# Kernel tuning notes

Hardware: AMD Instinct MI355X
Metric: run time of the kernel (lower is better)

## Reference

```python
import math
import jax
import jax.numpy as jnp
from jax import lax

D_MODEL = 1024
BATCH = 16
SEQ = 4096
DEPTH = 1
DEC_BATCH = 16
DEC_SEQ = 2048

N_META = 16
D_FF = 2816
EPS = 1e-6
H_A = 8
DH_A = 64
DV_A = 2 * DH_A
Q_BLOCK = 128
N_BUCKETS = 32
MAX_DISTANCE = 128
H_R = 16
N_R = 64
C_R = H_R * N_R
R_W = 64
R_A = 64
R_G = 128
LNX_EPS = 64e-5
ATT_QK = H_A * 2 * DH_A
ATT_V = H_A * DV_A
ATT_COLS = 2 * ATT_QK + ATT_V
RW_SIZES = (C_R, C_R, C_R, R_W, R_W, R_A, R_A, R_G)
RW_COLS = sum(RW_SIZES)
GATE_COLS = 2 * D_MODEL
N_IN = ATT_COLS + RW_COLS + GATE_COLS


def _split(x, sizes):
    cuts, acc = [], 0
    for s in sizes[:-1]:
        acc += s
        cuts.append(acc)
    return jnp.split(x, cuts, axis=-1)


def _rmsnorm(x, g):
    xf = x.astype(jnp.float32)
    y = xf * lax.rsqrt(jnp.mean(xf * xf, axis=-1, keepdims=True) + EPS)
    return (y * g.astype(jnp.float32)).astype(x.dtype)


def _swiglu(x, w_gate, w_up, w_down):
    return (jax.nn.silu(x @ w_gate) * (x @ w_up)) @ w_down


def _rel_bucket(rel):
    nb = N_BUCKETS // 2
    max_exact = nb // 2
    n = jnp.abs(rel)
    nf = jnp.maximum(n, 1).astype(jnp.float32)
    large = max_exact + (jnp.log(nf / max_exact) / math.log(MAX_DISTANCE / max_exact) * (nb - max_exact)).astype(jnp.int32)
    large = jnp.minimum(large, nb - 1)
    return (rel > 0).astype(jnp.int32) * nb + jnp.where(n < max_exact, n, large)


def _diff_attention(q, k, v, lam, rel_bias):
    B, L = q.shape[0], q.shape[1]
    n_blk = -(-L // Q_BLOCK)
    Lp = n_blk * Q_BLOCK
    qb = jnp.pad(q, ((0, 0), (0, Lp - L), (0, 0), (0, 0), (0, 0)))
    qb = jnp.moveaxis(qb.reshape(B, n_blk, Q_BLOCK, H_A, 2, DH_A), 1, 0)
    k1, k2 = k[..., 0, :], k[..., 1, :]
    k_pos = jnp.arange(L, dtype=jnp.int32)
    scale = DH_A ** -0.5
    table = rel_bias.astype(jnp.float32)

    def block(args):
        q_blk, start = args
        q_pos = start + jnp.arange(Q_BLOCK, dtype=jnp.int32)
        bias = jnp.transpose(table[_rel_bucket(k_pos[None, :] - q_pos[:, None])], (2, 0, 1))
        s1 = jnp.einsum('bqhd,bkhd->bhqk', q_blk[..., 0, :], k1) * scale + bias
        s2 = jnp.einsum('bqhd,bkhd->bhqk', q_blk[..., 1, :], k2) * scale + bias
        p = jax.nn.softmax(s1, axis=-1) - lam * jax.nn.softmax(s2, axis=-1)
        return jnp.einsum('bhqk,bkhd->bqhd', p, v)

    starts = jnp.arange(n_blk, dtype=jnp.int32) * Q_BLOCK
    out = lax.map(block, (qb, starts))
    return jnp.moveaxis(out, 0, 1).reshape(B, Lp, H_A, DV_A)[:, :L]


def _diff_attn_branch(p, l, P):
    B, L = p.shape[0], p.shape[1]
    q, k, v = _split(p.astype(jnp.float32), (ATT_QK, ATT_QK, ATT_V))
    q = q.reshape(B, L, H_A, 2, DH_A)
    k = k.reshape(B, L, H_A, 2, DH_A)
    v = v.reshape(B, L, H_A, DV_A)
    lam_init = 0.8 - 0.6 * math.exp(-0.3 * l)
    lam = (jnp.exp(jnp.sum(P['attn_lambda_q1'][l].astype(jnp.float32) * P['attn_lambda_k1'][l]))
           - jnp.exp(jnp.sum(P['attn_lambda_q2'][l].astype(jnp.float32) * P['attn_lambda_k2'][l])) + lam_init)
    o = _diff_attention(q, k, v, lam, P['rel_bias'])
    o = _rmsnorm(o, P['attn_subln'][l]) * (1.0 - lam_init)
    return o.reshape(B, L, ATT_V) @ P['w_attn_branch'][l]


def _centred_shift_mix(p, mu_prev, mu_next):
    prev = jnp.pad(p, ((0, 0), (1, 0), (0, 0)))[:, :-1]
    nxt = jnp.pad(p, ((0, 0), (0, 1), (0, 0)))[:, 1:]
    return p + mu_prev * (prev - p) + mu_next * (nxt - p)


def _wkv7_scan(r, w, k, v, a, b, reverse):
    def step(S, inp):
        r_t, w_t, k_t, v_t, a_t, b_t = inp
        sa = jnp.einsum('bhvk,bhk->bhv', S, a_t)
        S = S * w_t[:, :, None, :] + sa[..., None] * b_t[:, :, None, :] + v_t[..., None] * k_t[:, :, None, :]
        return S, jnp.einsum('bhvk,bhk->bhv', S, r_t)

    xs = tuple(jnp.moveaxis(t, 1, 0) for t in (r, w, k, v, a, b))
    S0 = jnp.zeros((r.shape[0], H_R, N_R, N_R), jnp.float32)
    _, ys = lax.scan(step, S0, xs, reverse=reverse)
    return jnp.moveaxis(ys, 0, 1)


def _rwkv7_direction(rh, vh, k, kk, wd, ad, w0, w2, a0, a2, k_a, r_k, reverse):
    B, L = k.shape[0], k.shape[1]
    logw = -jax.nn.softplus(-(w0 + jnp.tanh(wd) @ w2)) - 0.5
    decay = jnp.exp(-jnp.exp(logw)).reshape(B, L, H_R, N_R)
    a = jax.nn.sigmoid(a0 + ad @ a2)
    kd = (k * (1.0 + (a - 1.0) * k_a)).reshape(B, L, H_R, N_R)
    ah = a.reshape(B, L, H_R, N_R)
    y = _wkv7_scan(rh, decay, kd, vh, -kk, kk * ah, reverse)
    bonus = jnp.sum(rh * kd * r_k, axis=-1, keepdims=True) * vh
    return y, bonus


def _rwkv7_branch(p, l, P):
    B, L = p.shape[0], p.shape[1]
    p = _centred_shift_mix(p.astype(jnp.float32), P['rw_mu_prev'][l], P['rw_mu_next'][l])
    r, k, v, wd_f, wd_b, ad_f, ad_b, gd = _split(p, RW_SIZES)
    g = jax.nn.sigmoid(gd) @ P['rw_g2'][l]
    kk = (k * P['rw_k_k'][l]).reshape(B, L, H_R, N_R)
    kk = kk / jnp.maximum(jnp.sqrt(jnp.sum(kk * kk, axis=-1, keepdims=True)), 1e-12)
    rh = r.reshape(B, L, H_R, N_R)
    vh = v.reshape(B, L, H_R, N_R)
    y_f, bonus_f = _rwkv7_direction(rh, vh, k, kk, wd_f, ad_f, P['rw_w0'][l, 0], P['rw_w2'][l, 0],
                                    P['rw_a0'][l, 0], P['rw_a2'][l, 0], P['rw_k_a'][l], P['rw_r_k'][l], False)
    y_b, bonus_b = _rwkv7_direction(rh, vh, k, kk, wd_b, ad_b, P['rw_w0'][l, 1], P['rw_w2'][l, 1],
                                    P['rw_a0'][l, 1], P['rw_a2'][l, 1], P['rw_k_a'][l], P['rw_r_k'][l], True)
    y = y_f + y_b
    mu = jnp.mean(y, axis=-1, keepdims=True)
    var = jnp.mean(jnp.square(y - mu), axis=-1, keepdims=True)
    y = ((y - mu) * lax.rsqrt(var + LNX_EPS)).reshape(B, L, C_R) * P['rw_lnx_w'][l] + P['rw_lnx_b'][l]
    y = y + (bonus_f + bonus_b).reshape(B, L, C_R)
    return (y * g) @ P['w_rw_branch'][l]


def _layer(x, l, P):
    dt = x.dtype
    h = x + (0.5 * _swiglu(_rmsnorm(x, P['ffn1_norm'][l]), P['ffn1_w_gate'][l], P['ffn1_w_up'][l], P['ffn1_w_down'][l])).astype(dt)
    u = _rmsnorm(h, P['mix_norm'][l])
    p_att, p_rw, p_gate = _split(u @ P['w_in'][l], (ATT_COLS, RW_COLS, GATE_COLS))
    y_att = _diff_attn_branch(p_att, l, P)
    y_rw = _rwkv7_branch(p_rw, l, P)
    g_att, g_rw = jnp.split(jax.nn.sigmoid(p_gate.astype(jnp.float32)), 2, axis=-1)
    merged = g_att * y_att + g_rw * y_rw
    h = h + (merged @ P['w_out'][l]).astype(dt)
    h = h + (0.5 * _swiglu(_rmsnorm(h, P['ffn2_norm'][l]), P['ffn2_w_gate'][l], P['ffn2_w_up'][l], P['ffn2_w_down'][l])).astype(dt)
    return h


def _encode(x, P):
    B = x.shape[0]
    meta = jnp.broadcast_to(P['meta_tokens'].astype(x.dtype)[None], (B, N_META, D_MODEL))
    h = jnp.concatenate([meta, x], axis=1)
    for l in range(DEPTH):
        h = _layer(h, l, P)
    return _rmsnorm(h, P['final_norm'])[:, N_META:]


def setup_inputs(seed: int = 0) -> dict:
    key = jax.random.key(seed)
    ks = iter(jax.random.split(key, 48))
    f32 = jnp.float32

    def nrm(shape, scale):
        return jax.random.normal(next(ks), shape, f32) * scale

    def gain(shape):
        return 1.0 + nrm(shape, 0.02)

    def unif(shape, lo, hi):
        return jax.random.uniform(next(ks), shape, f32, lo, hi)

    return {
        'x_prompt': nrm((BATCH, SEQ, D_MODEL), 1.0),
        'x_sample': nrm((DEC_BATCH, DEC_SEQ, D_MODEL), 1.0),
        'meta_tokens': nrm((N_META, D_MODEL), 1.0),
        'rel_bias': nrm((N_BUCKETS, H_A), 0.5),
        'ffn1_norm': gain((DEPTH, D_MODEL)),
        'ffn1_w_gate': nrm((DEPTH, D_MODEL, D_FF), D_MODEL ** -0.5),
        'ffn1_w_up': nrm((DEPTH, D_MODEL, D_FF), D_MODEL ** -0.5),
        'ffn1_w_down': nrm((DEPTH, D_FF, D_MODEL), D_FF ** -0.5),
        'mix_norm': gain((DEPTH, D_MODEL)),
        'w_in': nrm((DEPTH, D_MODEL, N_IN), D_MODEL ** -0.5),
        'attn_lambda_q1': nrm((DEPTH, DH_A), 0.1),
        'attn_lambda_k1': nrm((DEPTH, DH_A), 0.1),
        'attn_lambda_q2': nrm((DEPTH, DH_A), 0.1),
        'attn_lambda_k2': nrm((DEPTH, DH_A), 0.1),
        'attn_subln': gain((DEPTH, DV_A)),
        'w_attn_branch': nrm((DEPTH, ATT_V, D_MODEL), ATT_V ** -0.5),
        'rw_mu_prev': unif((DEPTH, RW_COLS), 0.0, 0.5),
        'rw_mu_next': unif((DEPTH, RW_COLS), 0.0, 0.5),
        'rw_w0': unif((DEPTH, 2, C_R), -6.0, -1.0),
        'rw_w2': nrm((DEPTH, 2, R_W, C_R), 0.5 * R_W ** -0.5),
        'rw_a0': nrm((DEPTH, 2, C_R), 0.5),
        'rw_a2': nrm((DEPTH, 2, R_A, C_R), 0.5 * R_A ** -0.5),
        'rw_g2': nrm((DEPTH, R_G, C_R), R_G ** -0.5),
        'rw_k_k': 0.85 + nrm((DEPTH, C_R), 0.02),
        'rw_k_a': gain((DEPTH, C_R)),
        'rw_r_k': nrm((DEPTH, H_R, N_R), 0.1),
        'rw_lnx_w': gain((DEPTH, C_R)),
        'rw_lnx_b': nrm((DEPTH, C_R), 0.02),
        'w_rw_branch': nrm((DEPTH, C_R, D_MODEL), C_R ** -0.5),
# ... rest of the reference not shown
```

## Files before the change

### kernel.hip

```cpp
#include <hip/hip_runtime.h>
#include <hip/hip_cooperative_groups.h>
#include <stdint.h>
#include <string.h>
#include <stdio.h>
namespace cg = cooperative_groups;

typedef unsigned short u16;
typedef short bf16x8 __attribute__((ext_vector_type(8)));
typedef float f32x16 __attribute__((ext_vector_type(16)));
typedef float f32x4 __attribute__((ext_vector_type(4)));
typedef float f32x2 __attribute__((ext_vector_type(2)));
typedef unsigned u32x4 __attribute__((ext_vector_type(4)));
typedef unsigned u32x2 __attribute__((ext_vector_type(2)));
typedef __bf16 bf16x2_t __attribute__((ext_vector_type(2)));
typedef _Float16 f16x2_t __attribute__((ext_vector_type(2)));

#define NIN 8576
#define FFD 2816
#define EPSN 1e-6f
#define LOG2E 1.4426950408889634f
#define NGROUPS 6
#define PH_PER_G 13
#define NMETA_PH 4
#define NPHASES (1 + NMETA_PH + NGROUPS * PH_PER_G)
// ... 362 lines not shown
  int par = 0;
  if (c.tid == 0) bw[2] = atomicAdd(myctr, 1);
  asm volatile("s_waitcnt vmcnt(0) lgkmcnt(0)" ::: "memory");
  __builtin_amdgcn_s_barrier();
  int off = bw[2];
  int tm = 0, tn = 0;
  if (off < tcnt) { decode(off, tm, tn); g_tile(c, A, lda, M, tm * 128, W, K, tn * 128); g_prologue(c, nk); }
  while (off < tcnt) {
    f32x16 acc[2][2];
    zero_acc(acc);
    g_main(acc, c, nk, lds);
    const int ctm = tm, ctn = tn;
    par ^= 1;
    if (c.tid == 0) bw[2 + par] = atomicAdd(myctr, 1);
    asm volatile("s_waitcnt lgkmcnt(0)" ::: "memory");
    __builtin_amdgcn_s_barrier();
    off = bw[2 + par];
    if (off < tcnt) { decode(off, tm, tn); g_tile(c, A, lda, M, tm * 128, W, K, tn * 128); g_prologue(c, nk); }
    epi(acc, ctn * 128 + (wave & 1) * 64, ctm * 128 + (wave >> 1) * 64);
  }
}

__device__ __forceinline__ void epi_swiglu(const f32x16 (&acc)[2][2], int nbase, int tbase, int M, const float* ss, u16* ACT) {
  const int lane = ltid() & 63, l32 = lane & 31, h = lane >> 5;
  const int cb = (nbase >> 6) * 32;
#pragma unroll
  for (int tb = 0; tb < 2; ++tb) {
    const int tok = tbase + tb * 32 + l32;
    if (tok < M) {
      const float rs = rsqrtf(ss[tok] * (1.f / 1024.f) + EPSN);
      u16* dst = ACT + (size_t)tok * FFD + cb + 4 * h;
#pragma unroll
      for (int i = 0; i < 4; ++i) {
        float o[4];
#pragma unroll
        for (int j = 0; j < 4; ++j) {
          const float g = acc[0][tb][4 * i + j] * rs, u = acc[1][tb][4 * i + j] * rs;
          o[j] = g * sigm(g) * u;
        }
        *(u32x2*)(dst + 8 * i) = (u32x2){pk_bf16(o[0], o[1]), pk_bf16(o[2], o[3])};
      }
    }
  }
}

template <int MODE>
__device__ __forceinline__ void epi_resid(const f32x16 (&acc)[2][2], int nbase, int tbase, CP& p, const Grp& G) {
  const int lane = ltid() & 63, l32 = lane & 31, h = lane >> 5;
  const float scale = MODE == 1 ? 1.f : 0.5f;
  float* ssout = MODE == 0 ? p.ss1 : (MODE == 1 ? p.ss2 : p.ss3);
#pragma unroll
  for (int tb = 0; tb < 2; ++tb) {
    const int tok = tbase + tb * 32 + l32;
    const bool valid = tok < G.Mx;
    float sq = 0.f;
    if (valid) {
      float* hp = p.H + (size_t)tok * 1024;
      u16* hb = p.HB + (size_t)tok * 1024;
      const float* rp = G.x + (size_t)tok * 1024;
#pragma unroll
      for (int nb = 0; nb < 2; ++nb)
#pragma unroll
        for (int i = 0; i < 4; ++i) {
          const int n = nbase + nb * 32 + 8 * i + 4 * h;
          f32x4 r;
          if (MODE == 0) r = *(const f32x4*)(rp + n);
          else { const u32x2 rb = *(const u32x2*)(hb + n); r = (f32x4){bf_lo(rb.x), bf_hi(rb.x), bf_lo(rb.y), bf_hi(rb.y)}; }
          f32x4 v;
          v.x = r.x + scale * acc[nb][tb][4 * i + 0];
          v.y = r.y + scale * acc[nb][tb][4 * i + 1];
          v.z = r.z + scale * acc[nb][tb][4 * i + 2];
          v.w = r.w + scale * acc[nb][tb][4 * i + 3];
          sq += v.x * v.x + v.y * v.y + v.z * v.z + v.w * v.w;
          if (MODE == 2) *(f32x4*)(hp + n) = v;
          else *(u32x2*)(hb + n) = (u32x2){pk_bf16(v.x, v.y), pk_bf16(v.z, v.w)};
        }
    }
    sq += __shfl_xor(sq, 32);
    if (valid && h == 0) atomicAdd(ssout + tok, sq);
  }
}

__device__ void phase_mix(CP& p, const Grp& G) {
  const int total = G.M * 432;
  for (int idx = blockIdx.x * 256 + ltid(); idx < total; idx += gridDim.x * 256) {
    const int row = idx / 432, ch = idx - row * 432;
    int s, t;
    if (row < G.Mx) { s = row >> G.lgS; t = 16 + (row & (G.S - 1)); } else { s = (row - G.Mx) >> 4; t = (row - G.Mx) & 15; }
    const int col = ch * 8;
    const u16* pc = p.P + (size_t)row * NIN + 3072 + col;
    const u32x4 c = *(const u32x4*)pc;
    u32x4 pv = {0, 0, 0, 0}, nx = {0, 0, 0, 0};
    if (t > 0) pv = *(const u32x4*)(p.P + (size_t)rowof(G, s, t - 1) * NIN + 3072 + col);
    if (t < G.L - 1) nx = *(const u32x4*)(p.P + (size_t)rowof(G, s, t + 1) * NIN + 3072 + col);
    const f32x4 mp0 = *(const f32x4*)(p.mu_prev + col), mp1 = *(const f32x4*)(p.mu_prev + col + 4);
    const f32x4 mn0 = *(const f32x4*)(p.mu_next + col), mn1 = *(const f32x4*)(p.mu_next + col + 4);
    float o[8];
#pragma unroll
    for (int e = 0; e < 4; ++e) {
      const float c0 = bf_lo(c[e]), c1 = bf_hi(c[e]);
      const float mpa = e < 2 ? mp0[2 * e] : mp1[2 * e - 4], mpb = e < 2 ? mp0[2 * e + 1] : mp1[2 * e - 3];
      const float mna = e < 2 ? mn0[2 * e] : mn1[2 * e - 4], mnb = e < 2 ? mn0[2 * e + 1] : mn1[2 * e - 3];
      o[2 * e] = c0 + mpa * (bf_lo(pv[e]) - c0) + mna * (bf_lo(nx[e]) - c0);
      o[2 * e + 1] = c1 + mpb * (bf_hi(pv[e]) - c1) + mnb * (bf_hi(nx[e]) - c1);
    }
    if (col < 3072) {
      const int sec = col >> 10, ci = col & 1023, head = ci >> 6, c0 = ci & 63;
      const size_t ro = ((size_t)row * 16 + head) * 192 + sec * 64 + c0;
      const u32x4 pk = (u32x4){pk_f16(o[0], o[1]), pk_f16(o[2], o[3]), pk_f16(o[4], o[5]), pk_f16(o[6], o[7])};
      *(u32x4*)(p.RKV + ro) = pk;
      if (sec == 1) { *(u32x4*)(p.DIR0 + ro) = pk; *(u32x4*)(p.DIR1 + ro) = pk; }
    } else {
      const int fc = col - 3072;
      if (fc < 128) {
#pragma unroll
        for (int e = 0; e < 8; ++e) o[e] = 1.f - 2.f / (1.f + __expf(2.f * o[e]));
      } else if (fc >= 256) {
#pragma unroll
        for (int e = 0; e < 8; ++e) o[e] = sigm(o[e]);
      }
      *(u32x4*)(p.F + (size_t)row * 384 + fc) = (u32x4){pk_bf16(o[0], o[1]), pk_bf16(o[2], o[3]), pk_bf16(o[4], o[5]), pk_bf16(o[6], o[7])};
    }
  }
}

__device__ __forceinline__ void epi_decay(const f32x16 (&acc)[2][2], int nbase, int tbase, int M, const float* w0, u16* DIR) {
  const int lane = ltid() & 63, l32 = lane & 31, h = lane >> 5;
  const int head = nbase >> 6;
#pragma unroll
  for (int tb = 0; tb < 2; ++tb) {
    const int tok = tbase + tb * 32 + l32;
    if (tok < M) {
      u16* dst = DIR + ((size_t)tok * 16 + head) * 192;
#pragma unroll
      for (int nb = 0; nb < 2; ++nb)
#pragma unroll
        for (int i = 0; i < 4; ++i) {
          const int c = nb * 32 + 8 * i + 4 * h;
          const f32x4 w = *(const f32x4*)(w0 + nbase + c);
          float o[4];
#pragma unroll
          for (int j = 0; j < 4; ++j) o[j] = 0.6065306597126334f * sigm(w[j] + acc[nb][tb][4 * i + j]);
          *(u32x2*)(dst + c) = (u32x2){pk_f16(o[0], o[1]), pk_f16(o[2], o[3])};
        }
    }
  }
}

__device__ __forceinline__ void epi_adir(const f32x16 (&acc)[2][2], int nbase, int tbase, int M, CP& p, int dir) {
  const int lane = ltid() & 63, l32 = lane & 31, h = lane >> 5;
  const int head = nbase >> 6;
  u16* DIR = dir ? p.DIR1 : p.DIR0;
  const float* a0 = p.rw_a0 + dir * 1024;
#pragma unroll
  for (int tb = 0; tb < 2; ++tb) {
    const int tok = tbase + tb * 32 + l32;
    const bool valid = tok < M;
    const int tk = valid ? tok : M - 1;
    const size_t rec = ((size_t)tk * 16 + head) * 192;
    float nsq = 0.f;
#pragma unroll
    for (int nb = 0; nb < 2; ++nb)
#pragma unroll
      for (int i = 0; i < 4; ++i) {
        const int c = nb * 32 + 8 * i + 4 * h;
        const u32x2 kr = *(const u32x2*)(DIR + rec + 64 + c);
        const f32x4 kkw = *(const f32x4*)(p.k_k + nbase + c);
        const float q0 = h_lo(kr.x) * kkw[0], q1 = h_hi(kr.x) * kkw[1], q2 = h_lo(kr.y) * kkw[2], q3 = h_hi(kr.y) * kkw[3];
        nsq += q0 * q0 + q1 * q1 + q2 * q2 + q3 * q3;
      }
    nsq += __shfl_xor(nsq, 32);
    const float inv = 1.f / fmaxf(sqrtf(nsq), 1e-12f);
    if (valid) {
#pragma unroll
      for (int nb = 0; nb < 2; ++nb)
#pragma unroll
        for (int i = 0; i < 4; ++i) {
          const int c = nb * 32 + 8 * i + 4 * h;
          const u32x2 kr = *(const u32x2*)(DIR + rec + 64 + c);
          const float kv[4] = {h_lo(kr.x), h_hi(kr.x), h_lo(kr.y), h_hi(kr.y)};
          const f32x4 kkw = *(const f32x4*)(p.k_k + nbase + c);
          const f32x4 kaw = *(const f32x4*)(p.k_a + nbase + c);
          const f32x4 a0v = *(const f32x4*)(a0 + nbase + c);
          float kk[4], kd[4], bp[4];
#pragma unroll
          for (int j = 0; j < 4; ++j) {
            const float k = kv[j];
            kk[j] = k * kkw[j] * inv;
            const float aa = sigm(a0v[j] + acc[nb][tb][4 * i + j]);
            kd[j] = k * (1.f + (aa - 1.f) * kaw[j]);
            bp[j] = -kk[j] * aa;
          }
          if (dir == 0) *(u32x2*)(p.RKV + rec + 64 + c) = (u32x2){pk_f16(kk[0], kk[1]), pk_f16(kk[2], kk[3])};
          *(u32x2*)(DIR + rec + 64 + c) = (u32x2){pk_f16(kd[0], kd[1]), pk_f16(kd[2], kd[3])};
          *(u32x2*)(DIR + rec + 128 + c) = (u32x2){pk_f16(bp[0], bp[1]), pk_f16(bp[2], bp[3])};
        }
    }
  }
}

template <int LPR>
__device__ void scan_task(CP& p, const Grp& G, int task, char* lds) {
  constexpr int KPL = 64 / LPR, RPB = 256 / LPR, NSPLIT = 64 / RPB;
  const int part = task % NSPLIT, t1 = task / NSPLIT;
  const int dir = t1 & 1, head = (t1 >> 1) & 15, s = t1 >> 5;
  float* buf = (float*)lds;
  const u16* rkv = p.RKV;
  const u16* dr = dir ? p.DIR1 : p.DIR0;
  u16* Y = dir ? p.Y1 : p.Y0;
  const int tid = ltid();
  const int row = part * RPB + tid / LPR, kc = tid % LPR;
  const int L = G.L, nch = L >> 4;
  u32x4 pre[3];
  auto issue = [&](int c) {
#pragma unroll
    for (int i = 0; i < 3; ++i) {
      const int id = tid + 256 * i, st = id / 48, ci = id - st * 48;
      const int n = c * 16 + st, t = dir ? L - 1 - n : n;
      const size_t rec = ((size_t)rowof(G, s, t) * 16 + head) * 192;
      const u16* src = ci < 24 ? rkv + rec + ci * 8 : dr + rec + (ci - 24) * 8;
      pre[i] = *(const u32x4*)src;
    }
  };
  auto commit = [&](int b) {
#pragma unroll
    for (int i = 0; i < 3; ++i) {
      const int id = tid + 256 * i, st = id / 48, ci = id - st * 48;
      const int sec = ci >> 3;
      const int base = sec >= 3 ? (sec - 1) * 64 : (sec == 0 ? 64 : (sec == 1 ? 0 : 320));
      float f[8];
#pragma unroll
      for (int e = 0; e < 4; ++e) { f[2 * e] = h_lo(pre[i][e]); f[2 * e + 1] = h_hi(pre[i][e]); }
      if (sec == 3) {
#pragma unroll
        for (int e = 0; e < 8; ++e) f[e] = __expf(-f[e]);
      }
      float* d = buf + b * 6144 + st * 384 + base + (ci & 7) * 8;
      *(f32x4*)d = (f32x4){f[0], f[1], f[2], f[3]};
      *(f32x4*)(d + 4) = (f32x4){f[4], f[5], f[6], f[7]};
    }
  };
  float S[KPL];
#pragma unroll
  for (int i = 0; i < KPL; ++i) S[i] = 0.f;
  __syncthreads();
  issue(0);
  commit(0);
  __syncthreads();
  __builtin_amdgcn_s_setprio(3);
  for (int c = 0; c < nch; ++c) {
    if (c + 1 < nch) issue(c + 1);
    const float* b = buf + (c & 1) * 6144;
#pragma unroll 1
    for (int g0 = 0; g0 < 16; g0 += LPR) {
      float ykeep = 0.f;
#pragma unroll 2
      for (int j = 0; j < LPR; ++j) {
        const int st = g0 + j;
        const float* q = b + st * 384 + kc * KPL;
        f32x4 kk[KPL / 4], rr[KPL / 4], ww[KPL / 4], dd[KPL / 4], bb[KPL / 4];
#pragma unroll
        for (int jj = 0; jj < KPL / 4; ++jj) {
          kk[jj] = *(const f32x4*)(q + 4 * jj);
          rr[jj] = *(const f32x4*)(q + 64 + 4 * jj);
          ww[jj] = *(const f32x4*)(q + 128 + 4 * jj);
          dd[jj] = *(const f32x4*)(q + 192 + 4 * jj);
          bb[jj] = *(const f32x4*)(q + 256 + 4 * jj);
        }
        const float vv = b[st * 384 + 320 + row];
        float sa0 = 0.f, sa1 = 0.f;
#pragma unroll
        for (int jj = 0; jj < KPL / 4; ++jj) {
          sa0 += S[4 * jj] * kk[jj][0]; sa1 += S[4 * jj + 1] * kk[jj][1];
          sa0 += S[4 * jj + 2] * kk[jj][2]; sa1 += S[4 * jj + 3] * kk[jj][3];
        }
        float sa = sa0 + sa1;
        sa = LPR == 8 ? reduce8(sa) : reduce4(sa);
        float y0 = 0.f, y1 = 0.f;
#pragma unroll
        for (int jj = 0; jj < KPL / 4; ++jj)
#pragma unroll
          for (int e = 0; e < 4; ++e) {
            const float sn = S[4 * jj + e] * ww[jj][e] + (sa * bb[jj][e] + vv * dd[jj][e]);
            S[4 * jj + e] = sn;
            if (e & 1) y1 += sn * rr[jj][e]; else y0 += sn * rr[jj][e];
          }
        float y = y0 + y1;
        y = LPR == 8 ? reduce8(y) : reduce4(y);
        ykeep = (kc == j) ? y : ykeep;
      }
      const int n = c * 16 + g0 + kc, t = dir ? L - 1 - n : n;
      Y[(size_t)rowof(G, s, t) * 1024 + head * 64 + row] = bf16_1(ykeep);
    }
    if (c + 1 < nch) commit((c + 1) & 1);
    __syncthreads();
  }
  __builtin_amdgcn_s_setprio(0);
}

__device__ void attn_tile(CP& p, const Grp& G, int s, int hd, int qb, char* lds, float lam) {
  const int tid = ltid(), lane = tid & 63, wave = tid >> 6, l32 = lane & 31, h = lane >> 5;
  const int L = G.L, Lp = (G.L + 31) & ~31;
  const u16* Pb = p.P;
  float* lutl = (float*)(lds + 36864);
  char* qfl = lds + 38912 + tid * 16;
  __syncthreads();
  for (int i = tid; i < 511; i += 256) lutl[i] = p.lut[hd * 512 + i];
  const int q = 16 + qb * 128 + wave * 32 + l32;
  const int qc = s * G.S + (q - 16);
  const int qw0 = 16 + qb * 128 + wave * 32;
  u16* odst = p.O + (size_t)qc * 1024 + hd * 128;
  const int kkey = tid >> 3, kch = (tid & 7) ^ ((kkey >> 1) & 7);
  const u16* vsrc[2];
#pragma unroll
  for (int i = 0; i < 2; ++i) {
    const int c = tid + 256 * i, dv = c >> 2, c4 = (c & 3) ^ ((dv >> 2) & 3);
    vsrc[i] = p.VT + ((size_t)(s * 1024 + hd * 128 + dv) * Lp) + c4 * 8;
  }
  const unsigned lds0 = __builtin_amdgcn_readfirstlane((unsigned)(uintptr_t)(LAS char*)lds + wave * 1024);
  const int ntile = (L + 31) >> 5;
#pragma unroll 1
  for (int br = 0; br < 2; ++br) {
#pragma unroll
    for (int ks = 0; ks < 4; ++ks) {
      const u32x4 raw = *(const u32x4*)(Pb + (size_t)qc * NIN + hd * 128 + br * 64 + ks * 16 + h * 8);
      u32x4 sc;
#pragma unroll
      for (int e = 0; e < 4; ++e) sc[e] = pk_bf16(bf_lo(raw[e]) * 0.125f, bf_hi(raw[e]) * 0.125f);
      *(u32x4*)(qfl + ks * 4096) = sc;
    }
    const u16* kp = Pb + 1024 + hd * 128 + br * 64 + kch * 8;
    auto stage = [&](int kt) {
      const int kt0 = kt * 32;
      const unsigned sb = lds0 + (kt % 3) * 12288;
      int kr = kt0 + kkey; kr = kr < L ? kr : L - 1;
      glds16(kp + (size_t)rowof(G, s, kr) * NIN, sb);
      glds16(vsrc[0] + kt0, sb + 4096);
      glds16(vsrc[1] + kt0, sb + 8192);
    };
    f32x16 O[4];
#pragma unroll
    for (int mb = 0; mb < 4; ++mb)
#pragma unroll
      for (int r = 0; r < 16; ++r) O[mb][r] = 0.f;
    float mrun = -1e30f, lrun = 0.f;
    asm volatile("s_waitcnt vmcnt(0) lgkmcnt(0)" ::: "memory");
    __builtin_amdgcn_s_barrier();
    stage(0);
    if (ntile > 1) stage(1);
    const float cneg = lutl[0], cpos = lutl[510];
    for (int kt = 0; kt < ntile; ++kt) {
      const int kt0 = kt * 32;
      if (kt + 1 < ntile) asm volatile("s_waitcnt vmcnt(3)" ::: "memory");
      else asm volatile("s_waitcnt vmcnt(0)" ::: "memory");
      __builtin_amdgcn_s_barrier();
      if (kt + 2 < ntile) stage(kt + 2);
      const char* st = lds + (kt % 3) * 12288;
      f32x16 sacc;
#pragma unroll
      for (int r = 0; r < 16; ++r) sacc[r] = 0.f;
#pragma unroll
      for (int ks = 0; ks < 4; ++ks) {
        const bf16x8 kf = *(const bf16x8*)(st + l32 * 128 + (((ks * 2 + h) ^ ((l32 >> 1) & 7)) << 4));
        const bf16x8 qv = *(const bf16x8*)(qfl + ks * 4096);
        sacc = __builtin_amdgcn_mfma_f32_32x32x16_bf16(kf, qv, sacc, 0, 0, 0);
      }
      const bool farneg = (kt0 + 31) <= (qw0 - 128);
      const bool farpos = kt0 >= (qw0 + 31 + 128);
      float ps = 0.f, alpha;
      if ((farneg || farpos) && (kt0 + 32 <= L)) {
        const float cv = farneg ? cneg : cpos;
        float mx = fmaxf(fmaxf(sacc[0], sacc[1]), sacc[2]);
#pragma unroll
        for (int r = 3; r < 15; r += 2) mx = fmaxf(fmaxf(mx, sacc[r]), sacc[r + 1]);
        mx = fmaxf(mx, sacc[15]);
        mx = fmaxf(mx, __shfl_xor(mx, 32));
        const float mnew = fmaxf(mrun, mx * LOG2E + cv);
        alpha = __builtin_amdgcn_exp2f(mrun - mnew);
        mrun = mnew;
        const float sh = cv - mnew;
#pragma unroll
        for (int r = 0; r < 16; ++r) { sacc[r] = __builtin_amdgcn_exp2f(sacc[r] * LOG2E + sh); ps += sacc[r]; }
      } else {
        float mx = -1e30f;
        if (farneg || farpos) {
          const float cv = farneg ? cneg : cpos;
#pragma unroll
          for (int r = 0; r < 16; ++r) { sacc[r] = sacc[r] * LOG2E + cv; }
        } else {
#pragma unroll
          for (int r = 0; r < 16; ++r) {
            const int key = kt0 + 8 * (r >> 2) + 4 * h + (r & 3);
            int d = key - q + 255;
            d = d < 0 ? 0 : (d > 510 ? 510 : d);
            sacc[r] = sacc[r] * LOG2E + lutl[d];
          }
        }
        if (kt0 + 32 > L) {
#pragma unroll
          for (int r = 0; r < 16; ++r) {
            const int key = kt0 + 8 * (r >> 2) + 4 * h + (r & 3);
            if (key >= L) sacc[r] = -INFINITY;
          }
        }
#pragma unroll
        for (int r = 0; r < 16; ++r) mx = fmaxf(mx, sacc[r]);
        mx = fmaxf(mx, __shfl_xor(mx, 32));
        const float mnew = fmaxf(mrun, mx);
        alpha = __builtin_amdgcn_exp2f(mrun - mnew);
        mrun = mnew;
#pragma unroll
        for (int r = 0; r < 16; ++r) { sacc[r] = __builtin_amdgcn_exp2f(sacc[r] - mnew); ps += sacc[r]; }
      }
      lrun = lrun * alpha + ps;
      if (__any(alpha != 1.f)) {
#pragma unroll
        for (int mb = 0; mb < 4; ++mb)
#pragma unroll
          for (int r = 0; r < 16; ++r) O[mb][r] *= alpha;
      }
      bf16x8 pf[2];
#pragma unroll
      for (int s2 = 0; s2 < 2; ++s2) {
        u32x4 w;
#pragma unroll
        for (int e = 0; e < 4; ++e) w[e] = pk_bf16(sacc[8 * s2 + 2 * e], sacc[8 * s2 + 2 * e + 1]);
        pf[s2] = __builtin_bit_cast(bf16x8, w);
      }
#pragma unroll
      for (int mb = 0; mb < 4; ++mb)
#pragma unroll
        for (int s2 = 0; s2 < 2; ++s2) {
          const int vr = mb * 32 + l32;
          const bf16x8 vf = *(const bf16x8*)(st + 4096 + vr * 64 + (((2 * s2 + h) ^ ((vr >> 2) & 3)) << 4));
          O[mb] = __builtin_amdgcn_mfma_f32_32x32x16_bf16(vf, pf[s2], O[mb], 0, 0, 0);
        }
    }
    const float lt = lrun + __shfl_xor(lrun, 32);
    if (br == 0) {
      const float i1 = 1.f / lt;
#pragma unroll
      for (int mb = 0; mb < 4; ++mb)
#pragma unroll
        for (int i = 0; i < 4; ++i)
          if (q < L) *(u32x2*)(odst + mb * 32 + 8 * i + 4 * h) = (u32x2){pk_bf16(O[mb][4 * i] * i1, O[mb][4 * i + 1] * i1), pk_bf16(O[mb][4 * i + 2] * i1, O[mb][4 * i + 3] * i1)};
    } else {
      const float i2 = lam / lt;
      float ssq = 0.f;
#pragma unroll
      for (int mb = 0; mb < 4; ++mb)
#pragma unroll
        for (int i = 0; i < 4; ++i) {
          u32x2 w = {0, 0};
          if (q < L) w = *(const u32x2*)(odst + mb * 32 + 8 * i + 4 * h);
          const float o0 = bf_lo(w.x) - O[mb][4 * i] * i2, o1v = bf_hi(w.x) - O[mb][4 * i + 1] * i2, o2 = bf_lo(w.y) - O[mb][4 * i + 2] * i2, o3 = bf_hi(w.y) - O[mb][4 * i + 3] * i2;
          O[mb][4 * i] = o0; O[mb][4 * i + 1] = o1v; O[mb][4 * i + 2] = o2; O[mb][4 * i + 3] = o3;
          ssq += o0 * o0 + o1v * o1v + o2 * o2 + o3 * o3;
        }
      ssq += __shfl_xor(ssq, 32);
      const float rn = rsqrtf(ssq * (1.f / 128.f) + EPSN) * 0.8f;
      if (q < L) {
#pragma unroll
        for (int mb = 0; mb < 4; ++mb)
#pragma unroll
          for (int i = 0; i < 4; ++i) {
            const int dv = mb * 32 + 8 * i + 4 * h;
            const f32x4 g = *(const f32x4*)(p.subln + dv);
            *(u32x2*)(odst + dv) = (u32x2){pk_bf16(O[mb][4 * i] * rn * g.x, O[mb][4 * i + 1] * rn * g.y),
                                           pk_bf16(O[mb][4 * i + 2] * rn * g.z, O[mb][4 * i + 3] * rn * g.w)};
          }
      }
    }
  }
}

__device__ void phase_mixer(CP& p, const Grp& G, int g, char* lds) {
  if (G.nseq == 4) { for (int t = blockIdx.x; t < 256; t += gridDim.x) scan_task<8>(p, G, t, lds); }
  else { for (int t = blockIdx.x; t < 256; t += gridDim.x) scan_task<4>(p, G, t, lds); }
  const int nqb = G.S >> 7;
  const int natt = G.nseq * 8 * nqb;
  const float lam = p.lam[0];
  int* shw = (int*)(lds + 65536 - 16);
  while (true) {
    __syncthreads();
    if (ltid() == 0) *shw = atomicAdd(p.cnt + g, 1);
    __syncthreads();
    const int t = *shw;
    if (t >= natt) break;
    const int qb = t % nqb, r = t / nqb, hd = r & 7, s = r >> 3;
    attn_tile(p, G, s, hd, qb, lds, lam);
  }
}

__device__ void phase_post(CP& p, const Grp& G) {
  const int lane = ltid() & 63;
  const int nw = gridDim.x * 4;
  const int c0 = lane * 16, head = lane >> 2, hc = (lane & 3) * 16;
  for (int row = blockIdx.x * 4 + (ltid() >> 6); row < G.Mx; row += nw) {
    float y[16];
    {
      const u32x4 a0 = *(const u32x4*)(p.Y0 + (size_t)row * 1024 + c0), a1 = *(const u32x4*)(p.Y0 + (size_t)row * 1024 + c0 + 8);
      const u32x4 b0 = *(const u32x4*)(p.Y1 + (size_t)row * 1024 + c0), b1 = *(const u32x4*)(p.Y1 + (size_t)row * 1024 + c0 + 8);
#pragma unroll
      for (int e = 0; e < 4; ++e) {
        y[2 * e] = bf_lo(a0[e]) + bf_lo(b0[e]); y[2 * e + 1] = bf_hi(a0[e]) + bf_hi(b0[e]);
        y[8 + 2 * e] = bf_lo(a1[e]) + bf_lo(b1[e]); y[8 + 2 * e + 1] = bf_hi(a1[e]) + bf_hi(b1[e]);
      }
    }
    float s1 = 0.f;
#pragma unroll
    for (int e = 0; e < 16; ++e) s1 += y[e];
    s1 = reduce4(s1);
    const float mu = s1 * (1.f / 64.f);
    float s2 = 0.f;
#pragma unroll
    for (int e = 0; e < 16; ++e) { const float d = y[e] - mu; s2 += d * d; }
    s2 = reduce4(s2);
    const float rstd = rsqrtf(s2 * (1.f / 64.f) + 64e-5f);
    const size_t rec = ((size_t)row * 16 + head) * 192 + hc;
    float rr[16], vv[16], kd[16];
    {
      const u32x4 r0 = *(const u32x4*)(p.RKV + rec), r1 = *(const u32x4*)(p.RKV + rec + 8);
      const u32x4 v0 = *(const u32x4*)(p.RKV + rec + 128), v1 = *(const u32x4*)(p.RKV + rec + 136);
      const u32x4 f0 = *(const u32x4*)(p.DIR0 + rec + 64), f1 = *(const u32x4*)(p.DIR0 + rec + 72);
      const u32x4 g0 = *(const u32x4*)(p.DIR1 + rec + 64), g1 = *(const u32x4*)(p.DIR1 + rec + 72);
#pragma unroll
      for (int e = 0; e < 4; ++e) {
        rr[2 * e] = h_lo(r0[e]); rr[2 * e + 1] = h_hi(r0[e]); rr[8 + 2 * e] = h_lo(r1[e]); rr[8 + 2 * e + 1] = h_hi(r1[e]);
        vv[2 * e] = h_lo(v0[e]); vv[2 * e + 1] = h_hi(v0[e]); vv[8 + 2 * e] = h_lo(v1[e]); vv[8 + 2 * e + 1] = h_hi(v1[e]);
        kd[2 * e] = h_lo(f0[e]) + h_lo(g0[e]); kd[2 * e + 1] = h_hi(f0[e]) + h_hi(g0[e]);
        kd[8 + 2 * e] = h_lo(f1[e]) + h_lo(g1[e]); kd[8 + 2 * e + 1] = h_hi(f1[e]) + h_hi(g1[e]);
      }
    }
    float bs = 0.f;
#pragma unroll
    for (int e = 0; e < 16; ++e) bs += rr[e] * kd[e] * p.r_k[c0 + e];
    bs = reduce4(bs);
    const u32x4 g0 = *(const u32x4*)(p.G + (size_t)row * 1024 + c0), g1 = *(const u32x4*)(p.G + (size_t)row * 1024 + c0 + 8);
    float o[16];
#pragma unroll
    for (int e = 0; e < 16; ++e) {
      const unsigned gw = e < 8 ? g0[e >> 1] : g1[(e - 8) >> 1];
      const float gg = (e & 1) ? bf_hi(gw) : bf_lo(gw);
      o[e] = ((y[e] - mu) * rstd * p.lnx_w[c0 + e] + p.lnx_b[c0 + e] + bs * vv[e]) * gg;
    }
    u16* dst = (u16*)p.H + (size_t)row * 1024 + c0;
    *(u32x4*)dst = (u32x4){pk_bf16(o[0], o[1]), pk_bf16(o[2], o[3]), pk_bf16(o[4], o[5]), pk_bf16(o[6], o[7])};
    *(u32x4*)(dst + 8) = (u32x4){pk_bf16(o[8], o[9]), pk_bf16(o[10], o[11]), pk_bf16(o[12], o[13]), pk_bf16(o[14], o[15])};
  }
}

__device__ void phase_final(CP& p, const Grp& G) {
  const int lane = ltid() & 63;
  const int nw = gridDim.x * 4;
  for (int row = blockIdx.x * 4 + (ltid() >> 6); row < G.Mx; row += nw) {
    const float rs = rsqrtf(p.ss3[row] * (1.f / 1024.f) + EPSN);
    const float* hp = p.H + (size_t)row * 1024;
    float* op = G.out + (size_t)row * 1024;
#pragma unroll
    for (int i = 0; i < 4; ++i) {
      const f32x4 v = *(const f32x4*)(hp + i * 256 + lane * 4);
      const f32x4 g = *(const f32x4*)(p.final_norm + i * 256 + lane * 4);
      *(f32x4*)(op + i * 256 + lane * 4) = (f32x4){v.x * rs * g.x, v.y * rs * g.y, v.z * rs * g.z, v.w * rs * g.w};
    }
  }
}

__device__ void run_phase(CP& p, int ph, char* lds) {
  int* gctr = p.cnt + 64 + ph * 64;
  if (ph == 0) { phase_prep(p, lds); return; }
  int g, k;
  if (ph <= NMETA_PH) { g = -1; k = ph - 1; }
  else { g = (ph - 1 - NMETA_PH) / PH_PER_G; k = (ph - 1 - NMETA_PH) - g * PH_PER_G; }
  const Grp G = get_grp(p, g);
  const int Mall = G.M;
  const int M = G.Mx;
  u16* Pout = G.meta ? p.PM : p.P;
  switch (k) {
    case 0: phase_rows(p, G); break;
    case 1:
      gemm_phase(p.HB, 1024, M, p.W1A, 1024, 2 * FFD, lds, gctr, [&](const f32x16 (&acc)[2][2], int nb, int tb) { epi_swiglu(acc, nb, tb, M, p.ss0, p.ACT); });
      break;
    case 2:
      gemm_phase(p.ACT, FFD, M, p.WD1, FFD, 1024, lds, gctr, [&](const f32x16 (&acc)[2][2], int nb, int tb) { epi_resid<0>(acc, nb, tb, p, G); });
      break;
    case 3:
      gemm_phase(p.HB, 1024, M, p.WIN, 1024, NIN, lds, gctr, [&](const f32x16 (&acc)[2][2], int nbase, int tbase) {
        const int lane = ltid() & 63, l32 = lane & 31, h = lane >> 5;
#pragma unroll
        for (int tb = 0; tb < 2; ++tb) {
          const int tok = tbase + tb * 32 + l32;
          if (tok < M) {
            const float rs = rsqrtf(p.ss1[tok] * (1.f / 1024.f) + EPSN);
            if (!G.meta && nbase >= 2048 && nbase < 3072) {
              const int s = tok >> G.lgS, t = 16 + (tok & (G.S - 1));
              const int Lp = (G.L + 31) & ~31;
              const int pos = (t & ~12) | ((t & 4) << 1) | ((t & 8) >> 1);
              u16* vt = p.VT + ((size_t)(s * 1024 + (nbase - 2048)) * Lp) + pos;
#pragma unroll
              for (int nb = 0; nb < 2; ++nb)
#pragma unroll
                for (int r = 0; r < 16; ++r) {
                  const int dvl = nb * 32 + 8 * (r >> 2) + 4 * h + (r & 3);
                  vt[(size_t)dvl * Lp] = bf16_1(acc[nb][tb][r] * rs);
                }
            } else {
              u16* dst = Pout + (size_t)tok * NIN + nbase + 4 * h;
#pragma unroll
              for (int nb = 0; nb < 2; ++nb)
#pragma unroll
                for (int i = 0; i < 4; ++i)
                  *(u32x2*)(dst + nb * 32 + 8 * i) = (u32x2){pk_bf16(acc[nb][tb][4 * i] * rs, acc[nb][tb][4 * i + 1] * rs),
                                                             pk_bf16(acc[nb][tb][4 * i + 2] * rs, acc[nb][tb][4 * i + 3] * rs)};
            }
          }
        }
      });
      break;
    case 4: phase_mix(p, G); break;
    case 5:
      gemm_phase(p.F, 384, Mall, p.W2F, 64, 1024, lds, gctr, [&](const f32x16 (&acc)[2][2], int nb, int tb) { epi_decay(acc, nb, tb, Mall, p.rw_w0, p.DIR0); });
      gemm_phase(p.F + 64, 384, Mall, p.W2B, 64, 1024, lds, gctr + 8, [&](const f32x16 (&acc)[2][2], int nb, int tb) { epi_decay(acc, nb, tb, Mall, p.rw_w0 + 1024, p.DIR1); });
      gemm_phase(p.F + 128, 384, Mall, p.A2F, 64, 1024, lds, gctr + 16, [&](const f32x16 (&acc)[2][2], int nb, int tb) { epi_adir(acc, nb, tb, Mall, p, 0); });
      gemm_phase(p.F + 192, 384, Mall, p.A2B, 64, 1024, lds, gctr + 24, [&](const f32x16 (&acc)[2][2], int nb, int tb) { epi_adir(acc, nb, tb, Mall, p, 1); });
      gemm_phase(p.F + 256, 384, Mall, p.G2T, 128, 1024, lds, gctr + 32, [&](const f32x16 (&acc)[2][2], int nbase, int tbase) {
        const int lane = ltid() & 63, l32 = lane & 31, h = lane >> 5;
#pragma unroll
        for (int tb = 0; tb < 2; ++tb) {
          const int tok = tbase + tb * 32 + l32;
          if (tok < Mall) {
            u16* dst = p.G + (size_t)tok * 1024 + nbase + 4 * h;
#pragma unroll
            for (int nb = 0; nb < 2; ++nb)
#pragma unroll
              for (int i = 0; i < 4; ++i)
                *(u32x2*)(dst + nb * 32 + 8 * i) = (u32x2){pk_bf16(acc[nb][tb][4 * i], acc[nb][tb][4 * i + 1]), pk_bf16(acc[nb][tb][4 * i + 2], acc[nb][tb][4 * i + 3])};
          }
        }
      });
      break;
    case 6: phase_mixer(p, G, g, lds); break;
    case 7: phase_post(p, G); break;
    case 8: {
      const int nN = 8, nM = (M + 127) >> 7, nt = nN * nM;
      const int wave = ltid() >> 6;
      const int lane = ltid() & 63, l32 = lane & 31, h = lane >> 5;
      const int xcd = blockIdx.x & 7, g8 = gridDim.x >> 3;
      const int tq = nt >> 3, trm = nt & 7;
      const int tstart = xcd < trm ? xcd * (tq + 1) : trm * (tq + 1) + (xcd - trm) * tq;
      const int tcnt = tq + (xcd < trm ? 1 : 0);
      for (int off = blockIdx.x >> 3; off < tcnt; off += g8) {
        const int id = tstart + off, nig = 8 * nN, grp = id / nig, fm = grp * 8;
        const int gsz = (nM - fm) < 8 ? (nM - fm) : 8, idl = id - grp * nig;
        const int tm = fm + idl % gsz, tn = idl / gsz;
        const int nbase = tn * 128 + (wave & 1) * 64, tbase = tm * 128 + (wave >> 1) * 64;
#pragma unroll 1
        for (int pass = 0; pass < 2; ++pass) {
          f32x16 acc[2][2];
          zero_acc(acc);
          gemm_kloop(acc, pass ? (const u16*)p.H : p.O, 1024, M, tm * 128, pass ? p.WRW : p.WATT, 1024, tn * 128, 1024, lds);
#pragma unroll
          for (int tb = 0; tb < 2; ++tb) {
            const int tok = tbase + tb * 32 + l32;
            if (tok < M) {
              const u16* gp = p.P + (size_t)tok * NIN + 6528 + pass * 1024 + nbase + 4 * h;
              u16* dst = p.MERGED + (size_t)tok * 1024 + nbase + 4 * h;
#pragma unroll
              for (int nb = 0; nb < 2; ++nb)
#pragma unroll
                for (int i = 0; i < 4; ++i) {
                  const u32x2 ga = *(const u32x2*)(gp + nb * 32 + 8 * i);
                  float o0 = sigm(bf_lo(ga.x)) * acc[nb][tb][4 * i];
                  float o1 = sigm(bf_hi(ga.x)) * acc[nb][tb][4 * i + 1];
                  float o2 = sigm(bf_lo(ga.y)) * acc[nb][tb][4 * i + 2];
                  float o3 = sigm(bf_hi(ga.y)) * acc[nb][tb][4 * i + 3];
                  if (pass) {
                    const u32x2 pv = *(const u32x2*)(dst + nb * 32 + 8 * i);
                    o0 += bf_lo(pv.x); o1 += bf_hi(pv.x); o2 += bf_lo(pv.y); o3 += bf_hi(pv.y);
                  }
                  *(u32x2*)(dst + nb * 32 + 8 * i) = (u32x2){pk_bf16(o0, o1), pk_bf16(o2, o3)};
                }
            }
          }
        }
      }
    } break;
    case 9:
      gemm_phase(p.MERGED, 1024, M, p.WOUT, 1024, 1024, lds, gctr, [&](const f32x16 (&acc)[2][2], int nb, int tb) { epi_resid<1>(acc, nb, tb, p, G); });
      break;
    case 10:
      gemm_phase(p.HB, 1024, M, p.W2A, 1024, 2 * FFD, lds, gctr, [&](const f32x16 (&acc)[2][2], int nb, int tb) { epi_swiglu(acc, nb, tb, M, p.ss2, p.ACT); });
      break;
    case 11:
      gemm_phase(p.ACT, FFD, M, p.WD2, FFD, 1024, lds, gctr, [&](const f32x16 (&acc)[2][2], int nb, int tb) { epi_resid<2>(acc, nb, tb, p, G); });
      break;
    case 12: phase_final(p, G); break;
  }
}

__global__ void __launch_bounds__(256, 2) mega(Params p, int ph_lo, int ph_hi, int coop) {
  __shared__ __attribute__((aligned(16))) char lds[65536 + 16];
  uint4& xb_words = *(uint4*)(lds + 65536);
  CP* pp = (CP*)__builtin_amdgcn_kernarg_segment_ptr();
  asm volatile("" : "+s"(pp));
  if (threadIdx.x == 0) xb_words = make_uint4(0u, 0u, 0u, 0u);
  __syncthreads();
  const XcdBarrier xb = xcd_barrier_post(pp->bar, (volatile LAS unsigned*)&xb_words);
  for (int ph = ph_lo; ph < ph_hi; ++ph) {
    run_phase(*pp, ph, lds);
    if (coop && ph + 1 < ph_hi) {
      if (ph == 0) cg::this_grid().sync();
      else xcd_barrier(xb);
    }
  }
}

extern "C" void kernel_launch(void* const* d_in, const int* in_sizes, int n_in, void* d_out, int out_size, void* d_ws,
                              size_t ws_size, hipStream_t stream) {
  Params p;
  memset(&p, 0, sizeof(p));
  const float** f = (const float**)&p;
  for (int i = 0; i < 35; ++i) f[i] = (const float*)d_in[i];
  p.out = (float*)d_out;
  char* w = (char*)d_ws;
  size_t off = 0;
  auto alloc = [&](size_t bytes) { char* r = w + off; off += (bytes + 255) & ~(size_t)255; return r; };
  p.W1A = (u16*)alloc((size_t)2 * FFD * 1024 * 2);
  p.WD1 = (u16*)alloc((size_t)1024 * FFD * 2);
  p.WIN = (u16*)alloc((size_t)NIN * 1024 * 2);
  p.WATT = (u16*)alloc((size_t)1024 * 1024 * 2);
  p.WRW = (u16*)alloc((size_t)1024 * 1024 * 2);
  p.WOUT = (u16*)alloc((size_t)1024 * 1024 * 2);
  p.W2A = (u16*)alloc((size_t)2 * FFD * 1024 * 2);
  p.WD2 = (u16*)alloc((size_t)1024 * FFD * 2);
  p.W2F = (u16*)alloc((size_t)1024 * 64 * 2);
  p.W2B = (u16*)alloc((size_t)1024 * 64 * 2);
  p.A2F = (u16*)alloc((size_t)1024 * 64 * 2);
  p.A2B = (u16*)alloc((size_t)1024 * 64 * 2);
  p.G2T = (u16*)alloc((size_t)1024 * 128 * 2);
// ... 42 lines not shown
```

Measured before the change: 18.94 ms.

## Deepen attention K/V prefetch to five LDS stages and keep Q in registers

The attention tile now keeps the scaled Q fragments in registers instead of staging them through LDS. The K/V ring buffer grows from three to five slots with four tiles in flight, and the vmcnt waits are adjusted to match. All K and V fragments for a tile are loaded from LDS up front, with sched_barriers separating the loads from the MFMA chains. The aim is to hide global-load latency and LDS read latency behind the MFMAs, at the cost of more LDS and VGPR use, which can lower occupancy.

New measurement: 18.71 ms. No clear change (-1.3%).

```diff
diff --git a/kernel.hip b/kernel.hip
--- a/kernel.hip
+++ b/kernel.hip
@@ -688,8 +688,7 @@
   const int tid = ltid(), lane = tid & 63, wave = tid >> 6, l32 = lane & 31, h = lane >> 5;
   const int L = G.L, Lp = (G.L + 31) & ~31;
   const u16* Pb = p.P;
-  float* lutl = (float*)(lds + 36864);
-  char* qfl = lds + 38912 + tid * 16;
+  float* lutl = (float*)(lds + 61440);
   __syncthreads();
   for (int i = tid; i < 511; i += 256) lutl[i] = p.lut[hd * 512 + i];
   const int q = 16 + qb * 128 + wave * 32 + l32;
@@ -707,18 +706,19 @@
   const int ntile = (L + 31) >> 5;
 #pragma unroll 1
   for (int br = 0; br < 2; ++br) {
+    bf16x8 qv[4];
 #pragma unroll
     for (int ks = 0; ks < 4; ++ks) {
       const u32x4 raw = *(const u32x4*)(Pb + (size_t)qc * NIN + hd * 128 + br * 64 + ks * 16 + h * 8);
       u32x4 sc;
 #pragma unroll
       for (int e = 0; e < 4; ++e) sc[e] = pk_bf16(bf_lo(raw[e]) * 0.125f, bf_hi(raw[e]) * 0.125f);
-      *(u32x4*)(qfl + ks * 4096) = sc;
+      qv[ks] = __builtin_bit_cast(bf16x8, sc);
     }
     const u16* kp = Pb + 1024 + hd * 128 + br * 64 + kch * 8;
     auto stage = [&](int kt) {
       const int kt0 = kt * 32;
-      const unsigned sb = lds0 + (kt % 3) * 12288;
+      const unsigned sb = lds0 + (kt % 5) * 12288;
       int kr = kt0 + kkey; kr = kr < L ? kr : L - 1;
       glds16(kp + (size_t)rowof(G, s, kr) * NIN, sb);
       glds16(vsrc[0] + kt0, sb + 4096);
@@ -732,25 +732,38 @@
     float mrun = -1e30f, lrun = 0.f;
     asm volatile("s_waitcnt vmcnt(0) lgkmcnt(0)" ::: "memory");
     __builtin_amdgcn_s_barrier();
-    stage(0);
-    if (ntile > 1) stage(1);
+#pragma unroll
+    for (int s0 = 0; s0 < 4; ++s0)
+      if (s0 < ntile) stage(s0);
     const float cneg = lutl[0], cpos = lutl[510];
     for (int kt = 0; kt < ntile; ++kt) {
       const int kt0 = kt * 32;
-      if (kt + 1 < ntile) asm volatile("s_waitcnt vmcnt(3)" ::: "memory");
-      else asm volatile("s_waitcnt vmcnt(0)" ::: "memory");
+      {
+        const int rem = ntile - 1 - kt;
+        if (rem >= 3) asm volatile("s_waitcnt vmcnt(9)" ::: "memory");
+        else if (rem == 2) asm volatile("s_waitcnt vmcnt(6)" ::: "memory");
+        else if (rem == 1) asm volatile("s_waitcnt vmcnt(3)" ::: "memory");
+        else asm volatile("s_waitcnt vmcnt(0)" ::: "memory");
+      }
       __builtin_amdgcn_s_barrier();
-      if (kt + 2 < ntile) stage(kt + 2);
-      const char* st = lds + (kt % 3) * 12288;
+      if (kt + 4 < ntile) stage(kt + 4);
+      const char* st = lds + (kt % 5) * 12288;
       f32x16 sacc;
 #pragma unroll
       for (int r = 0; r < 16; ++r) sacc[r] = 0.f;
-#pragma unroll
-      for (int ks = 0; ks < 4; ++ks) {
-        const bf16x8 kf = *(const bf16x8*)(st + l32 * 128 + (((ks * 2 + h) ^ ((l32 >> 1) & 7)) << 4));
-        const bf16x8 qv = *(const bf16x8*)(qfl + ks * 4096);
-        sacc = __builtin_amdgcn_mfma_f32_32x32x16_bf16(kf, qv, sacc, 0, 0, 0);
-      }
+      bf16x8 kf[4], vf[4][2];
+#pragma unroll
+      for (int ks = 0; ks < 4; ++ks) kf[ks] = *(const bf16x8*)(st + l32 * 128 + (((ks * 2 + h) ^ ((l32 >> 1) & 7)) << 4));
+#pragma unroll
+      for (int mb = 0; mb < 4; ++mb)
+#pragma unroll
+        for (int s2 = 0; s2 < 2; ++s2) {
+          const int vr = mb * 32 + l32;
+          vf[mb][s2] = *(const bf16x8*)(st + 4096 + vr * 64 + (((2 * s2 + h) ^ ((vr >> 2) & 3)) << 4));
+        }
+      __builtin_amdgcn_sched_barrier(0);
+#pragma unroll
+      for (int ks = 0; ks < 4; ++ks) sacc = __builtin_amdgcn_mfma_f32_32x32x16_bf16(kf[ks], qv[ks], sacc, 0, 0, 0);
       const bool farneg = (kt0 + 31) <= (qw0 - 128);
       const bool farpos = kt0 >= (qw0 + 31 + 128);
       float ps = 0.f, alpha;
@@ -813,14 +826,12 @@
         for (int e = 0; e < 4; ++e) w[e] = pk_bf16(sacc[8 * s2 + 2 * e], sacc[8 * s2 + 2 * e + 1]);
         pf[s2] = __builtin_bit_cast(bf16x8, w);
       }
-#pragma unroll
-      for (int mb = 0; mb < 4; ++mb)
-#pragma unroll
-        for (int s2 = 0; s2 < 2; ++s2) {
-          const int vr = mb * 32 + l32;
-          const bf16x8 vf = *(const bf16x8*)(st + 4096 + vr * 64 + (((2 * s2 + h) ^ ((vr >> 2) & 3)) << 4));
-          O[mb] = __builtin_amdgcn_mfma_f32_32x32x16_bf16(vf, pf[s2], O[mb], 0, 0, 0);
-        }
+      __builtin_amdgcn_sched_barrier(0);
+#pragma unroll
+      for (int s2 = 0; s2 < 2; ++s2)
+#pragma unroll
+        for (int mb = 0; mb < 4; ++mb)
+          O[mb] = __builtin_amdgcn_mfma_f32_32x32x16_bf16(vf[mb][s2], pf[s2], O[mb], 0, 0, 0);
     }
     const float lt = lrun + __shfl_xor(lrun, 32);
     if (br == 0) {
```
